# Optimization experiments

Measured on AMD Instinct MI355X. Metric: run time of the kernel, lower is better.

Reference implementation:

```python
import jax
import jax.numpy as jnp
from jax import lax

D_MODEL = 1024
BATCH = 2
SEQ = 16384
DEPTH = 4

GRID_W = 64
CTX_LEN = 256
HEAD_DIM = 64
N_BRANCH = 4
BRANCH_W = 256
A_WIDTH = 256
NA_HEADS = 4
NA_WIN_R = 8
NA_WIN_C = 16
GQA_Q_HEADS = 4
GQA_KV_HEADS = 2
GQA_GROUP = GQA_Q_HEADS // GQA_KV_HEADS
Q_BLOCK = 128
ROPE_THETA = 10000.0
RWKV_HEADS = 4
RW = RWKV_HEADS * HEAD_DIM
LORA_W = 64
LORA_A = 64
LORA_G = 128
RW_SHIFT = 3 * RW + LORA_W + LORA_A
D_FF = 2816
NORM_EPS = 1e-6
LN_X_EPS = 64e-5

COLS_A = 3 * A_WIDTH
COLS_NA = 3 * NA_HEADS * HEAD_DIM
COLS_GQA = (GQA_Q_HEADS + 2 * GQA_KV_HEADS) * HEAD_DIM
COLS_RW = RW_SHIFT + LORA_G
D_IN = COLS_A + COLS_NA + COLS_GQA + COLS_RW


def rmsnorm(x, g):
    xf = x.astype(jnp.float32)
    y = xf * lax.rsqrt(jnp.mean(xf * xf, axis=-1, keepdims=True) + NORM_EPS)
    return (y * g.astype(jnp.float32)).astype(x.dtype)


def modulate(h, shift, scale):
    return h * (1 + scale) + shift


def dwconv3(x, w):
    xp = jnp.pad(x, ((0, 0), (1, 1), (0, 0)))
    return xp[:, :-2] * w[0] + xp[:, 1:-1] * w[1] + xp[:, 2:] * w[2]


def to_heads(x, n_heads):
    b, t, _ = x.shape
    return x.reshape(b, t, n_heads, HEAD_DIM).transpose(0, 2, 1, 3)


def from_heads(x):
    b, h, t, d = x.shape
    return x.transpose(0, 2, 1, 3).reshape(b, t, h * d)


def axial_rope_tables(n_tok):
    t = jnp.arange(n_tok)
    row = (t // GRID_W).astype(jnp.float32)
    col = (t % GRID_W).astype(jnp.float32)
    n_freq = HEAD_DIM // 4
    inv_freq = ROPE_THETA ** (-jnp.arange(n_freq, dtype=jnp.float32) / n_freq)
    ang = jnp.concatenate([row[:, None] * inv_freq, col[:, None] * inv_freq], axis=-1)
    return jnp.cos(ang), jnp.sin(ang)


def apply_rope(x, cos, sin):
    xf = x.astype(jnp.float32).reshape(x.shape[:-1] + (HEAD_DIM // 2, 2))
    x1, x2 = xf[..., 0], xf[..., 1]
    out = jnp.stack([x1 * cos - x2 * sin, x1 * sin + x2 * cos], axis=-1)
    return out.reshape(x.shape).astype(x.dtype)


def grouped_attend(q, k, v):
    s = jnp.einsum('bngqd,bnkd->bngqk', q, k, preferred_element_type=jnp.float32)
    p = jax.nn.softmax(s, axis=-1).astype(v.dtype)
    return jnp.einsum('bngqk,bnkd->bngqd', p, v)


def mixer_a(z, w_conv):
    bg, cg, xin = z[..., :A_WIDTH], z[..., A_WIDTH:2 * A_WIDTH], z[..., 2 * A_WIDTH:]
    return bg * dwconv3(cg * xin, w_conv)


def na_tables(rows):
    wr = min(NA_WIN_R, rows)
    i = jnp.arange(rows)
    j = jnp.arange(GRID_W)
    rs = jnp.clip(i - wr // 2, 0, rows - wr)
    cs = jnp.clip(j - NA_WIN_C // 2, 0, GRID_W - NA_WIN_C)
    kr = rs[:, None] + jnp.arange(wr)
    kc = cs[:, None] + jnp.arange(NA_WIN_C)
    key_idx = kr[:, None, :, None] * GRID_W + kc[None, :, None, :]
    dr = kr - i[:, None] + (NA_WIN_R - 1)
    dc = kc - j[:, None] + (NA_WIN_C - 1)
    bias_idx = dr[:, None, :, None] * (2 * NA_WIN_C - 1) + dc[None, :, None, :]
    n_keys = wr * NA_WIN_C
    return key_idx.reshape(rows, GRID_W, n_keys), bias_idx.reshape(rows, GRID_W, n_keys)


def na_latent(q, k, v, kc, vc, bias_flat, key_idx, bias_idx):
    b, h, t, d = q.shape
    rows = t // GRID_W
    q_rows = jnp.moveaxis(q.reshape(b, h, rows, GRID_W, d), 2, 0)

    def one_row(args):
        q_row, kidx, bidx = args
        k_nb = jnp.take(k, kidx, axis=2)
        v_nb = jnp.take(v, kidx, axis=2)
        s_loc = jnp.einsum('bhqd,bhqkd->bhqk', q_row, k_nb, preferred_element_type=jnp.float32)
        s_loc = s_loc + bias_flat[:, bidx].astype(jnp.float32)
        s_ctx = jnp.einsum('bhqd,bhkd->bhqk', q_row, kc, preferred_element_type=jnp.float32)
        p = jax.nn.softmax(jnp.concatenate([s_loc, s_ctx], axis=-1), axis=-1).astype(v.dtype)
        nk = k_nb.shape[3]
        return (jnp.einsum('bhqk,bhqkd->bhqd', p[..., :nk], v_nb)
                + jnp.einsum('bhqk,bhkd->bhqd', p[..., nk:], vc))

    out = lax.map(one_row, (q_rows, key_idx, bias_idx))
    return jnp.moveaxis(out, 0, 2).reshape(b, h, t, d)


def mixer_b(zc, zl, na_bias, key_idx, bias_idx, with_ctx):
    scale = HEAD_DIM ** -0.5
    w = NA_HEADS * HEAD_DIM
    qc, kc, vc = to_heads(zc[..., :w], NA_HEADS), to_heads(zc[..., w:2 * w], NA_HEADS), to_heads(zc[..., 2 * w:], NA_HEADS)
    ql, kl, vl = to_heads(zl[..., :w], NA_HEADS), to_heads(zl[..., w:2 * w], NA_HEADS), to_heads(zl[..., 2 * w:], NA_HEADS)
    yl = na_latent(ql * scale, kl, vl, kc, vc, na_bias.reshape(NA_HEADS, -1), key_idx, bias_idx)
    yc = None
    if with_ctx:
        yc = from_heads(grouped_attend((qc * scale)[:, :, None], kc, vc)[:, :, 0])
    return yc, from_heads(yl)


def gqa_qkv(z, q_norm, k_norm):
    nq = GQA_Q_HEADS * HEAD_DIM
    nkv = GQA_KV_HEADS * HEAD_DIM
    q = rmsnorm(to_heads(z[..., :nq], GQA_Q_HEADS), q_norm) * HEAD_DIM ** -0.5
    k = rmsnorm(to_heads(z[..., nq:nq + nkv], GQA_KV_HEADS), k_norm)
    v = to_heads(z[..., nq + nkv:], GQA_KV_HEADS)
    return q, k, v


def mixer_c(zc, zl, q_norm, k_norm, cos, sin, with_ctx):
    qc, kc, vc = gqa_qkv(zc, q_norm, k_norm)
    ql, kl, vl = gqa_qkv(zl, q_norm, k_norm)
    ql = apply_rope(ql, cos, sin)
    kl = apply_rope(kl, cos, sin)
    k_all = jnp.concatenate([kl, kc], axis=2)
    v_all = jnp.concatenate([vl, vc], axis=2)
    b, _, t, d = ql.shape
    q_blocks = jnp.moveaxis(ql.reshape(b, GQA_KV_HEADS, GQA_GROUP, t // Q_BLOCK, Q_BLOCK, d), 3, 0)
    out = lax.map(lambda blk: grouped_attend(blk, k_all, v_all), q_blocks)
    yl = jnp.moveaxis(out, 0, 3).reshape(b, GQA_Q_HEADS, t, d)
    yc = None
    if with_ctx:
        lc = qc.shape[2]
        oc = grouped_attend(qc.reshape(b, GQA_KV_HEADS, GQA_GROUP, lc, d), kc, vc)
        yc = from_heads(oc.reshape(b, GQA_Q_HEADS, lc, d))
    return yc, from_heads(yl)


def rwkv_streams(z, mu, w0, w2, a0, a2, k_k, k_a, reverse):
    b, t, _ = z.shape
    zs = z[..., :RW_SHIFT]
    if reverse:
        nb = jnp.pad(zs[:, 1:], ((0, 0), (0, 1), (0, 0)))
    else:
        nb = jnp.pad(zs[:, :-1], ((0, 0), (1, 0), (0, 0)))
    zs = zs + mu * (nb - zs)
    r, k, v = zs[..., :RW], zs[..., RW:2 * RW], zs[..., 2 * RW:3 * RW]
    lw = zs[..., 3 * RW:3 * RW + LORA_W]
    la = zs[..., 3 * RW + LORA_W:]
    w_log = (w0 + jnp.tanh(lw) @ w2).astype(jnp.float32)
    w = jnp.exp(-jnp.exp(-jax.nn.softplus(-w_log) - 0.5))
    a = jax.nn.sigmoid(a0 + la @ a2)
    kk = (k * k_k).reshape(b, t, RWKV_HEADS, HEAD_DIM).astype(jnp.float32)
    kk = kk * lax.rsqrt(jnp.maximum(jnp.sum(kk * kk, axis=-1, keepdims=True), 1e-24))
    k = k * (1 + (a - 1) * k_a)
    shp = (b, t, RWKV_HEADS, HEAD_DIM)
    return r.reshape(shp), w.reshape(shp), k.reshape(shp), v.reshape(shp), kk, a.reshape(shp)


def rwkv_scan(s0, r, w, k, v, kk, a, reverse, emit):
    seq = tuple(jnp.moveaxis(u.astype(jnp.float32), 1, 0) for u in (r, w, k, v, kk, a))

    def step(s, inp):
        r_t, w_t, k_t, v_t, kk_t, a_t = inp
        sa = jnp.einsum('bhvk,bhk->bhv', s, kk_t)
        s = (s * w_t[:, :, None, :] - sa[..., None] * (kk_t * a_t)[:, :, None, :]
             + v_t[..., None] * k_t[:, :, None, :])
        return s, (jnp.einsum('bhvk,bhk->bhv', s, r_t) if emit else None)

    s, y = lax.scan(step, s0, seq, reverse=reverse)
    return s, (jnp.moveaxis(y, 0, 1) if emit else None)


def rwkv_bonus(streams, r_k):
    r, _, k, v, _, _ = streams
    return jnp.sum(r * k * r_k, axis=-1, keepdims=True) * v


def rwkv_readout(ys, bonus, lg, g2, ln_w, ln_b):
    y = ys[0] + ys[1]
    mean = jnp.mean(y, axis=-1, keepdims=True)
    var = jnp.mean(jnp.square(y - mean), axis=-1, keepdims=True)
    y = (y - mean) * lax.rsqrt(var + LN_X_EPS) * ln_w.reshape(RWKV_HEADS, HEAD_DIM) + ln_b.reshape(RWKV_HEADS, HEAD_DIM)
    y = y.astype(lg.dtype) + bonus[0] + bonus[1]
    b, t = lg.shape[:2]
    return y.reshape(b, t, RW) * (jax.nn.sigmoid(lg) @ g2)


def mixer_d(zc, zl, mu, w0, w2, a0, a2, k_k, k_a, r_k, g2, ln_w, ln_b, with_ctx):
    b = zl.shape[0]
    ys_l, bon_l, ys_c, bon_c = [], [], [], []
    for d in range(2):
        rev = d == 1
        sc = rwkv_streams(zc, mu[d], w0[d], w2[d], a0[d], a2[d], k_k, k_a, rev)
        sl = rwkv_streams(zl, mu[d], w0[d], w2[d], a0[d], a2[d], k_k, k_a, rev)
        s0 = jnp.zeros((b, RWKV_HEADS, HEAD_DIM, HEAD_DIM), jnp.float32)
        s_ctx, yc = rwkv_scan(s0, *sc, reverse=rev, emit=with_ctx)
        _, yl = rwkv_scan(s_ctx, *sl, reverse=rev, emit=True)
        ys_l.append(yl)
        bon_l.append(rwkv_bonus(sl, r_k))
        if with_ctx:
            ys_c.append(yc)
            bon_c.append(rwkv_bonus(sc, r_k))
    out_l = rwkv_readout(ys_l, bon_l, zl[..., RW_SHIFT:], g2, ln_w, ln_b)
    out_c = rwkv_readout(ys_c, bon_c, zc[..., RW_SHIFT:], g2, ln_w, ln_b) if with_ctx else None
    return out_c, out_l


def merge_branches(h, ys, w_branch, w_gate, b_gate, w_o):
    gates = jax.nn.sigmoid(h @ w_gate + b_gate)
    acc = gates[..., :D_MODEL] * (ys[0] @ w_branch[0])
    for i in range(1, N_BRANCH):
        acc = acc + gates[..., i * D_MODEL:(i + 1) * D_MODEL] * (ys[i] @ w_branch[i])
    return acc @ w_o


def conv_ffn(h, w_up, w_conv, w_down):
    u = dwconv3(h @ w_up, w_conv)
    return (u[..., :D_FF] * jax.nn.silu(u[..., D_FF:])) @ w_down


def setup_inputs(seed: int = 0) -> dict:
    key = jax.random.key(seed)
    ks = iter(jax.random.split(key, 40))
    L = DEPTH
    D = D_MODEL

    def nrm(shape, scale):
        return jax.random.normal(next(ks), shape, jnp.float32) * scale

    def unif(shape, lo, hi):
# ... rest of the reference not shown
```

## Files before the change

### kernel.hip

```cpp
#include <hip/hip_runtime.h>
#include <hip/hip_cooperative_groups.h>
#include <hip/hip_bf16.h>
#include <cstdio>
#include <cstdint>
#include <cmath>
namespace cg = cooperative_groups;

#define DI __device__ __forceinline__
#define LAS __attribute__((address_space(3)))
#define CAS4 __attribute__((address_space(4)))
typedef unsigned short bf16_t;
typedef short bf16x8 __attribute__((ext_vector_type(8)));
typedef float f32x4 __attribute__((ext_vector_type(4)));
typedef float f32x2 __attribute__((ext_vector_type(2)));
typedef float f32x16 __attribute__((ext_vector_type(16)));
typedef unsigned u32x4 __attribute__((ext_vector_type(4)));
typedef short s16x4 __attribute__((ext_vector_type(4)));
typedef __bf16 bf16x2_t __attribute__((ext_vector_type(2)));

constexpr int DM = 1024, TLAT = 16384, NLAT = 32768, CTXL = 256, NROW = 33280, NLAYER = 4;
constexpr int DIN = 3072, DFF = 2816;
constexpr int C_NAQ = 768, C_NAK = 1024, C_NAV = 1280, C_GQ = 1536, C_GK = 1792, C_GV = 1920;
constexpr int C_RR = 2048, C_RK = 2304, C_RV = 2560, C_LW = 2816, C_LA = 2880, C_LG = 2944;
constexpr float C2 = 0.125f * 1.4426950408889634f;
// ... 89 lines not shown
    PG8_WAIT_V(6); PG8_BAR;
    for (;;) {
        const bool has_next = S.next(ui + 1, nxt, ao_, bo_);
        const char* nA = has_next ? g.base + ao_ : cA; const char* nB = has_next ? g.base + bo_ : cB;
        const int nt = cur.nt;
        for (int t = 0; t < nt; t += 2) {
            const bool last = (t == nt - 2);
            const char* a1 = cA + (size_t)(t + 1) * kstep;
            const char* a2 = last ? nA : cA + (size_t)(t + 2) * kstep; const char* b2 = last ? nB : cB + (size_t)(t + 2) * kstep;
            const char* a3 = a2 + kstep; const char* b3 = b2 + kstep;
            PG8_LDB(B0, 0, 0); PG8_LDB(B1, 0, 1); PG8_SCHED; PG8_LDA(At, 0, 0); PG8_STAGE(PG8_SA(1, 1), a1 + hstepA, voffA);
            PG8_WAIT_V(8); PG8_WAIT_L(0); PG8_BAR; PG8_MMA(0, 0, At, B0); PG8_MMA(0, 1, At, B1); PG8_BAR; PG8_SCHED;
            PG8_LDA(At, 0, 1); PG8_STAGE(PG8_SB(0, 0), b2, voffB); PG8_STAGE(PG8_SB(0, 1), b2 + hstepB, voffB); PG8_STAGE(PG8_SA(0, 0), a2, voffA);
            PG8_WAIT_V(8); PG8_WAIT_L(0); PG8_BAR; PG8_MMA(1, 0, At, B0); PG8_MMA(1, 1, At, B1); PG8_BAR; PG8_SCHED;
            PG8_LDB(B0, 1, 0); PG8_LDB(B1, 1, 1); PG8_SCHED; PG8_LDA(At, 1, 0); PG8_STAGE(PG8_SA(0, 1), a2 + hstepA, voffA);
            PG8_WAIT_V(8); PG8_WAIT_L(0); PG8_BAR; PG8_MMA(0, 0, At, B0); PG8_MMA(0, 1, At, B1); PG8_BAR; PG8_SCHED;
            PG8_LDA(At, 1, 1); PG8_STAGE(PG8_SB(1, 0), b3, voffB); PG8_STAGE(PG8_SB(1, 1), b3 + hstepB, voffB); PG8_STAGE(PG8_SA(1, 0), a3, voffA);
            PG8_WAIT_V(8); PG8_WAIT_L(0); PG8_BAR; PG8_MMA(1, 0, At, B0); PG8_MMA(1, 1, At, B1); PG8_BAR; PG8_SCHED;
        }
        if (wr == 0) PG8_BAR;
        E(acc, cur, wr, wc, fr, fq);
        if (!has_next) break;
#pragma unroll
        for (int a = 0; a < 2; ++a)
#pragma unroll
            for (int b = 0; b < 2; ++b)
#pragma unroll
                for (int m = 0; m < 4; ++m)
#pragma unroll
                    for (int n = 0; n < 2; ++n) acc[a][b][m][n] = (f32x4){0.f, 0.f, 0.f, 0.f};
        cur = nxt; cA = nA; cB = nB; ++ui;
        if (wr == 1) PG8_BAR;
    }
    PG8_WAIT_V(0);
    PG8_BAR;
#undef PG8_SA
#undef PG8_SB
#undef PG8_STAGE
#undef PG8_LDA
#undef PG8_LDB
#undef PG8_MMA
#undef PG8_WAIT_V
#undef PG8_WAIT_L
#undef PG8_BAR
#undef PG8_SCHED
}

DI void xcd_tile(int L, int nM, int nN, int& pm, int& pn) {
    const int nwg = nM * nN; int wgid = L; { const int q = nwg / 8, r = nwg % 8, xcd = wgid % 8, off = wgid / 8; wgid = (xcd < r ? xcd * (q + 1) : r * (q + 1) + (xcd - r) * q) + off; }
    const int nig = 8 * nN, gid = wgid / nig, fm = gid * 8, gsz = (nM - fm) < 8 ? (nM - fm) : 8;
    pm = fm + ((wgid % nig) % gsz); pn = (wgid % nig) / gsz;
}
struct SchedPlain {
    int nM, nN, G, c, nt; long a0, b0; int lda, ldb;
    DI bool next(int i, Unit& u, long& a_off, long& b_off) const {
        const int L = i * G + c; if (L >= nM * nN) return false;
        xcd_tile(L, nM, nN, u.pm, u.pn); a_off = a0 + (long)u.pm * 256 * lda * 2; b_off = b0 + (long)u.pn * 256 * ldb * 2; u.nt = nt; u.kind = 0; return true; }
};
struct SchedMerge {
    int G, c, nrt;
    DI bool next(int i, Unit& u, long& a_off, long& b_off) const {
        const int L = (i >> 3) * G + c; if (L >= nrt * 4) return false;
        const int sub = i & 7; xcd_tile(L, nrt, 4, u.pm, u.pn); u.kind = sub;
        if (sub < 4) { a_off = (long)WS_YS + ((long)u.pm * 256 * 1024 + sub * 256) * 2; b_off = (long)(WS_W + W_BR) + ((long)u.pn * 256 * 1024 + sub * 256) * 2; u.nt = 4; }
        else { a_off = (long)WS_H + (long)u.pm * 256 * 1024 * 2; b_off = (long)(WS_W + W_GATE) + ((long)((u.pn * 4 + (sub - 4)) * 256) * 1024) * 2; u.nt = 16; }
        return true; }
};
struct SchedUp {
    int G, c, ntm;
    DI static void tile_seq(int tm, int& base, int& len, int& j) {
        if (tm < 67) { base = 0; len = TLAT; j = tm; } else if (tm < 134) { base = TLAT; len = TLAT; j = tm - 67; }
        else { const int x = tm - 134; base = NLAT + (x >> 1) * CTXL; len = CTXL; j = x & 1; } }
    DI bool next(int i, Unit& u, long& a_off, long& b_off) const {
        const int L = i * G + c; if (L >= ntm * 22) return false;
        xcd_tile(L, ntm, 22, u.pm, u.pn); int base, len, j; tile_seq(u.pm, base, len, j);
        a_off = (long)WS_H + ((long)(base + 248 * j - 1) * 1024) * 2; b_off = (long)(WS_W + W_UP) + (long)u.pn * 256 * 1024 * 2; u.nt = 16; u.kind = 0; return true; }
};

struct EpiStore {
    bf16_t* O; int ldc;
    DI void operator()(const f32x4 (&acc)[2][2][4][2], const Unit& u, int wr, int wc, int fr_in, int fq_in) const {
        int ln_; asm volatile("v_mbcnt_lo_u32_b32 %0, -1, 0\n\tv_mbcnt_hi_u32_b32 %0, -1, %0" : "=v"(ln_)); const int fr = ln_ & 15, fq = ln_ >> 4; (void)fr_in; (void)fq_in;
        const int row0 = u.pm * 256 + wr * 64 + fr, col0 = u.pn * 256 + wc * 32 + 8 * fq;
#pragma unroll
        for (int ai = 0; ai < 2; ++ai)
#pragma unroll
            for (int m = 0; m < 4; ++m) { bf16_t* rowp = O + (size_t)(row0 + ai * 128 + m * 16) * ldc + col0;
#pragma unroll
                for (int bj = 0; bj < 2; ++bj) { const f32x4 v0 = acc[ai][bj][m][0], v1 = acc[ai][bj][m][1];
                    u32x4 w; w.x = cvtpk(v0[0], v0[1]); w.y = cvtpk(v0[2], v0[3]); w.z = cvtpk(v1[0], v1[1]); w.w = cvtpk(v1[2], v1[3]);
                    *(u32x4*)(rowp + bj * 128) = w; } }
    }
};
struct EpiMerge {
    unsigned char* stash; const float* bgate; bf16_t* O;
    DI void operator()(const f32x4 (&acc)[2][2][4][2], const Unit& u, int wr, int wc, int fr_in, int fq_in) const {
        int ln_; asm volatile("v_mbcnt_lo_u32_b32 %0, -1, 0\n\tv_mbcnt_hi_u32_b32 %0, -1, %0" : "=v"(ln_)); const int fr = ln_ & 15, fq = ln_ >> 4; (void)fr_in; (void)fq_in;
        unsigned char* st = stash + (size_t)blockIdx.x * 524288;
        if (u.kind < 4) {
            unsigned char* pb = st + (size_t)u.kind * 131072 + (size_t)(wr * 64 + fr) * 512 + (wc * 32 + 8 * fq) * 2;
#pragma unroll
            for (int ai = 0; ai < 2; ++ai)
#pragma unroll
                for (int m = 0; m < 4; ++m)
#pragma unroll
                    for (int bj = 0; bj < 2; ++bj) { const f32x4 v0 = acc[ai][bj][m][0], v1 = acc[ai][bj][m][1];
                        u32x4 w; w.x = cvtpk(v0[0], v0[1]); w.y = cvtpk(v0[2], v0[3]); w.z = cvtpk(v1[0], v1[1]); w.w = cvtpk(v1[2], v1[3]);
                        *(u32x4*)(pb + (size_t)(ai * 128 + m * 16) * 512 + bj * 256) = w; }
            asm volatile("s_waitcnt vmcnt(0)" ::: "memory");
        } else {
// ... 407 lines not shown
  int ph = 0, nbar_ = 0;
#ifndef NBARX
#define NBARX 1
#endif
#ifndef SKIPMASK
#define SKIPMASK 0
#endif
#ifndef REPMASK
#define REPMASK 0
#endif
#define PHASE_BEGIN(id) if (ph >= lo && ph < hi && !((SKIPMASK >> (id)) & 1)) for (int rep_ = 0; rep_ < ((((REPMASK) >> (id)) & 1) ? 2 : 1); ++rep_) { const CAS4 Args* Ap_ = (const CAS4 Args*)__builtin_amdgcn_kernarg_segment_ptr(); asm volatile("" : "+s"(Ap_)); const CAS4 Args& A = *Ap_; \
  unsigned char* ws = A.ws; unsigned* ctl = (unsigned*)(ws + WS_CTL); float* MOD = (float*)(ws + WS_MOD); float* XC = (float*)(ws + WS_XC); float* BONUS = (float*)(ws + WS_BONUS); \
  bf16_t* H = (bf16_t*)(ws + WS_H); bf16_t* Z = (bf16_t*)(ws + WS_Z); bf16_t* YS = (bf16_t*)(ws + WS_YS); bf16_t* WAE = (bf16_t*)(ws + WS_WA); bf16_t* WAA = WAE + (size_t)2 * NROW * 256; float* YSC = (float*)(ws + WS_YSC); \
  (void)ctl; (void)MOD; (void)XC; (void)BONUS; (void)H; (void)Z; (void)YS; (void)WAE; (void)WAA; (void)YSC; \
  int tid; asm volatile("v_mbcnt_lo_u32_b32 %0, -1, 0\n\tv_mbcnt_hi_u32_b32 %0, -1, %0" : "=v"(tid)); tid += wave0_ * 64; const int lane = tid & 63, wave = __builtin_amdgcn_readfirstlane(tid >> 6); const int gw = bx * 8 + wave; (void)lane; (void)gw;
#define FRESH_TID(v) int v; asm volatile("v_mbcnt_lo_u32_b32 %0, -1, 0\n\tv_mbcnt_hi_u32_b32 %0, -1, %0" : "=v"(v)); v += wave0_ * 64;
#define PHASE_END } if (ph >= lo && ph + 1 < hi) { FRESH_TID(tb_) const CAS4 Args* Ab_ = (const CAS4 Args*)__builtin_amdgcn_kernarg_segment_ptr(); asm volatile("" : "+s"(Ab_)); for (int bi_ = 0; bi_ < NBARX; ++bi_) { ++nbar_; grid_barrier((unsigned*)(Ab_->ws + WS_CTL), (unsigned)nbar_ * (unsigned)G, tb_); } } ++ph;

  PHASE_BEGIN(0)
    {
      LAS float* sl = (LAS float*)(lds + 72 * 1024);
      for (int i = tid; i < 3 * 1024; i += NTHREADS) { const int s = i >> 10, k = i & 1023;
        const float c = (s < 2) ? A.in[I_C][s * 1024 + k] : A.in[I_CCTX][k]; sl[i] = c * sigmoidf_(c); }
      __syncthreads();
      LAS float* red = (LAS float*)(lds + 88 * 1024);
      for (int it = bx; it < NLAYER * 96; it += G) {
        const int l = it / 96, c0 = (it % 96) * 64;
        const float* wp = A.in[I_ADAW] + (size_t)l * 1024 * 6144 + c0 + lane;
        float a0 = 0.f, a1 = 0.f, a2 = 0.f;
        for (int k = wave * 128; k < wave * 128 + 128; ++k) { const float w = wp[(size_t)k * 6144]; a0 += sl[k] * w; a1 += sl[1024 + k] * w; a2 += sl[2048 + k] * w; }
        red[(wave * 3 + 0) * 64 + lane] = a0; red[(wave * 3 + 1) * 64 + lane] = a1; red[(wave * 3 + 2) * 64 + lane] = a2;
        __syncthreads();
        if (tid < 192) { const int s = tid >> 6, ln = tid & 63; float r = A.in[I_ADAB][l * 6144 + c0 + ln];
          for (int w = 0; w < 8; ++w) r += red[(w * 3 + s) * 64 + ln];
          MOD[((size_t)(l * 3 + s)) * 6144 + c0 + ln] = r; }
        __syncthreads();
      }
    }
    convert_weights(A, 0, lds, gw, NGW, wave, lane);
  PHASE_END

  PHASE_BEGIN(1)
    for (int row = gw; row < NROW; row += NGW) {
      const int s = (row < NLAT) ? (row >> 14) : 2;
      const float* xo = (row < NLAT) ? A.in[I_X] + (size_t)row * 1024 : A.in[I_CTX] + (size_t)(row - NLAT) * 1024;
      const float* md = MOD + (size_t)(0 * 3 + s) * 6144;
      row_phase(xo, nullptr, nullptr, nullptr, nullptr, H + (size_t)row * 1024, A.in[I_NMIXPRE], md, md + 1024, lane);
    }
  PHASE_END

  for (int l = 0; l < NLAYER; ++l) {
    PHASE_BEGIN(2)
      pg8::Gemm g{(const char*)ws, 1024, 1024};
      pg8::SchedPlain S{130, 12, G, bx, 16, (long)WS_H, (long)(WS_W + W_IN), 1024, 1024};
      pg8::EpiStore E{Z, DIN};
      pg8::gemm_phase<pg8::EpiStore, pg8::SchedPlain, false>(lds, g, S, E, tid);
    PHASE_END

    PHASE_BEGIN(3)
      if (rep_ == 0) {
        const float* qn = A.in[I_QNORM] + l * 64; const float* kn = A.in[I_KNORM] + l * 64;
        for (long idx = (long)bx * NTHREADS + tid; idx < (long)NROW * 48; idx += (long)G * NTHREADS) {
          const int part = (int)(idx & 7), h6 = (int)((idx >> 3) % 6), row = (int)(idx / 48);
          bf16_t* p = Z + (size_t)row * DIN + C_GQ + 64 * h6 + 8 * part;
          float f[8]; unpack8(*(const u32x4*)p, f);
          float ss = 0.f;
#pragma unroll
          for (int i = 0; i < 8; ++i) ss += f[i] * f[i];
          ss = red8(ss);
          const float rs = __builtin_amdgcn_rsqf(ss * (1.f / 64.f) + 1e-6f);
          const bool isq = h6 < 4; const float* nw = isq ? qn : kn; const float scl = isq ? C2 : 1.f;
#pragma unroll
          for (int i = 0; i < 8; ++i) f[i] = f[i] * rs * nw[8 * part + i] * scl;
          if (row < NLAT) {
            const int t = row & (TLAT - 1); const float gr = (float)(t >> 6), gc = (float)(t & 63);
#pragma unroll
            for (int pp = 0; pp < 4; ++pp) { const int pi = 4 * part + pp;
              const float invf = exp2f(-(float)(pi & 15) * (13.287712379549449f / 16.f));
              const float ang = (pi < 16 ? gr : gc) * invf; const float cs = __cosf(ang), sn = __sinf(ang);
              const float x1 = f[2 * pp], x2 = f[2 * pp + 1]; f[2 * pp] = x1 * cs - x2 * sn; f[2 * pp + 1] = x1 * sn + x2 * cs; }
          }
          *(u32x4*)p = pack8(f);
        }
      }
      {
        FRESH_TID(tid)
        const float* cw = A.in[I_CONVA] + l * 3 * 256;
        for (long idx = (long)bx * NTHREADS + tid; idx < (long)NROW * 32; idx += (long)G * NTHREADS) {
          const int g8 = (int)(idx & 31), row = (int)(idx >> 5); int t, len; row_seq(row, t, len);
          const bf16_t* zr = Z + (size_t)row * DIN;
          if (rep_ == 0) { bf16_t* qp = Z + (size_t)row * DIN + C_NAQ + 8 * g8; float f[8]; unpack8(*(const u32x4*)qp, f);
#pragma unroll
            for (int i = 0; i < 8; ++i) f[i] *= C2;
            *(u32x4*)qp = pack8(f); }
          float bg[8], c0[8], x0[8], c1[8], x1[8], c2[8], x2[8];
          unpack8(*(const u32x4*)(zr + 8 * g8), bg);
          unpack8(*(const u32x4*)(zr + 256 + 8 * g8), c1); unpack8(*(const u32x4*)(zr + 512 + 8 * g8), x1);
          if (t > 0) { unpack8(*(const u32x4*)(zr - DIN + 256 + 8 * g8), c0); unpack8(*(const u32x4*)(zr - DIN + 512 + 8 * g8), x0); }
          else {
#pragma unroll
            for (int i = 0; i < 8; ++i) { c0[i] = 0.f; x0[i] = 0.f; } }
          if (t < len - 1) { unpack8(*(const u32x4*)(zr + DIN + 256 + 8 * g8), c2); unpack8(*(const u32x4*)(zr + DIN + 512 + 8 * g8), x2); }
          else {
#pragma unroll
            for (int i = 0; i < 8; ++i) { c2[i] = 0.f; x2[i] = 0.f; } }
          float o[8];
#pragma unroll
          for (int i = 0; i < 8; ++i) { const int c = 8 * g8 + i; o[i] = bg[i] * (cw[c] * (c0[i] * x0[i]) + cw[256 + c] * (c1[i] * x1[i]) + cw[512 + c] * (c2[i] * x2[i])); }
          *(u32x4*)(YS + (size_t)row * 1024 + 8 * g8) = pack8(o);
        }
      }
      {
        FRESH_TID(tid)
        const int ln = tid & 63, wv = __builtin_amdgcn_readfirstlane(tid >> 6), d = wv >> 2, nq = wv & 3, r32 = ln & 31, hi = ln >> 5;
        LAS unsigned char* AT = lds;
        const float* mu = A.in[I_MU] + (size_t)l * 2 * 896;
        bf16x8 Bf[2][2][4]; float bias0[2], bias1[2];
#pragma unroll
        for (int nt = 0; nt < 2; ++nt) {
          const int c = 64 * nq + 32 * nt + r32;
          bias0[nt] = A.in[I_W0][(l * 2 + d) * 256 + c]; bias1[nt] = A.in[I_A0][(l * 2 + d) * 256 + c];
#pragma unroll
          for (int ks = 0; ks < 4; ++ks) { float f0[8], f1[8];
#pragma unroll
            for (int i = 0; i < 8; ++i) { const size_t o = ((size_t)(l * 2 + d) * 64 + 16 * ks + 8 * hi + i) * 256 + c; f0[i] = A.in[I_W2][o]; f1[i] = A.in[I_A2][o]; }
            Bf[0][nt][ks] = __builtin_bit_cast(bf16x8, pack8(f0)); Bf[1][nt][ks] = __builtin_bit_cast(bf16x8, pack8(f1)); }
        }
        for (int tile = bx; tile < 520; tile += G) {
          const int R0 = tile * 64;
          __syncthreads();
          for (int i = tid; i < 2 * 64 * 16; i += NTHREADS) {
            const int dd = i >> 10, rem = i & 1023, r = rem >> 4, j8 = (rem & 15) * 8, row = R0 + r; int t, len; row_seq(row, t, len);
            const int nb = dd ? t + 1 : t - 1; const bool nv = (nb >= 0) && (nb < len);
            float zc[8], zn[8];
            unpack8(*(const u32x4*)(Z + (size_t)row * DIN + C_LW + j8), zc);
            if (nv) unpack8(*(const u32x4*)(Z + (size_t)(row + (dd ? 1 : -1)) * DIN + C_LW + j8), zn);
            else {
#pragma unroll
              for (int e = 0; e < 8; ++e) zn[e] = 0.f; }
            const f32x4 m0 = *(const f32x4*)(mu + dd * 896 + 768 + j8), m1 = *(const f32x4*)(mu + dd * 896 + 768 + j8 + 4);
            float v[8];
#pragma unroll
            for (int e = 0; e < 8; ++e) { v[e] = zc[e] + (e < 4 ? m0[e] : m1[e - 4]) * (zn[e] - zc[e]); if (j8 < 64) v[e] = 1.f - 2.f * __builtin_amdgcn_rcpf(__builtin_amdgcn_exp2f(2.8853900817779268f * v[e]) + 1.f); }
            *(LAS u32x4*)(AT + ((dd * 2 + (j8 >> 6)) * 64 + r) * 144 + (j8 & 63) * 2) = pack8(v);
          }
          __syncthreads();
          f32x16 acc[2][2][2];
#pragma unroll
          for (int m = 0; m < 2; ++m)
#pragma unroll
            for (int mt = 0; mt < 2; ++mt)
#pragma unroll
              for (int nt = 0; nt < 2; ++nt) acc[m][mt][nt] = f32x16{};
#pragma unroll
          for (int m = 0; m < 2; ++m)
#pragma unroll
            for (int mt = 0; mt < 2; ++mt)
#pragma unroll
              for (int ks = 0; ks < 4; ++ks) {
                const bf16x8 af = *(const LAS bf16x8*)(AT + ((d * 2 + m) * 64 + 32 * mt + r32) * 144 + (16 * ks + 8 * hi) * 2);
#pragma unroll
                for (int nt = 0; nt < 2; ++nt) acc[m][mt][nt] = __builtin_amdgcn_mfma_f32_32x32x16_bf16(af, Bf[m][nt][ks], acc[m][mt][nt], 0, 0, 0);
              }
#pragma unroll
// ... 83 lines not shown
        f32x2 Sa = (f32x2){0.f, 0.f}, Sb = (f32x2){0.f, 0.f};
        for (int cc = 0; cc < 520; ++cc) {
          if (wave >= 4) {
            if (cc + 2 < 520) SCAN_LOAD(cc + 2, RB);
            if (cc + 1 < 520) SCAN_PREP(cc + 1, RA);
            if (cc > 0) SCAN_YOUT(cc - 1);
#pragma unroll
            for (int i = 0; i < 8; ++i) RA[i] = RB[i];
          } else {
            const LAS float* sbuf = buf + (cc & 1) * (6 * 32 * 64) + 4 * kg;
            LAS float* yb = ybuf + (cc & 1) * 2048 + (4 * wave + rsub) * 4 + (kg >> 2);
            f32x4 W4 = *(const LAS f32x4*)(sbuf + 0 * 2048), K4 = *(const LAS f32x4*)(sbuf + 1 * 2048), B4 = *(const LAS f32x4*)(sbuf + 2 * 2048),
                  P4 = *(const LAS f32x4*)(sbuf + 3 * 2048), R4 = *(const LAS f32x4*)(sbuf + 4 * 2048);
            float vv = sbuf[5 * 2048 - 4 * kg + vrow];
            f32x4 Rp = R4;
#pragma unroll
            for (int st = 0; st < 32; ++st) {
              const int sn = (st + 1) & 31;
              const LAS float* sp = sbuf + sn * 64;
              const f32x4 W4n = *(const LAS f32x4*)(sp + 0 * 2048), K4n = *(const LAS f32x4*)(sp + 1 * 2048), B4n = *(const LAS f32x4*)(sp + 2 * 2048),
                          P4n = *(const LAS f32x4*)(sp + 3 * 2048), R4n = *(const LAS f32x4*)(sp + 4 * 2048);
              const float vvn = sp[5 * 2048 - 4 * kg + vrow];
              f32x2 p = Sa * (f32x2){K4[0], K4[1]}; p = __builtin_elementwise_fma(Sb, (f32x2){K4[2], K4[3]}, p);
              float sa = p[0] + p[1];
              if (st > 0) {
                f32x2 q = Sa * (f32x2){Rp[0], Rp[1]}; q = __builtin_elementwise_fma(Sb, (f32x2){Rp[2], Rp[3]}, q);
                float yq = q[0] + q[1]; yq += DPPF(yq, 0xB1); yq += DPPF(yq, 0x4E);
                yb[(st - 1) * 64] = yq;
              }
              sa = allreduce16(sa);
              const f32x2 vv2 = (f32x2){vv, vv}, nsa = (f32x2){-sa, -sa};
              f32x2 ta = __builtin_elementwise_fma(nsa, (f32x2){B4[0], B4[1]}, vv2 * (f32x2){P4[0], P4[1]});
              f32x2 tb = __builtin_elementwise_fma(nsa, (f32x2){B4[2], B4[3]}, vv2 * (f32x2){P4[2], P4[3]});
              Sa = __builtin_elementwise_fma(Sa, (f32x2){W4[0], W4[1]}, ta);
              Sb = __builtin_elementwise_fma(Sb, (f32x2){W4[2], W4[3]}, tb);
              Rp = R4;
              W4 = W4n; K4 = K4n; B4 = B4n; P4 = P4n; R4 = R4n; vv = vvn;
            }
            { f32x2 q = Sa * (f32x2){Rp[0], Rp[1]}; q = __builtin_elementwise_fma(Sb, (f32x2){Rp[2], Rp[3]}, q);
              float yq = q[0] + q[1]; yq += DPPF(yq, 0xB1); yq += DPPF(yq, 0x4E);
              yb[31 * 64] = yq; }
          }
          __syncthreads();
        }
        if (wave >= 4) SCAN_YOUT(519);
        __syncthreads();
#undef SCAN_LOAD
#undef SCAN_YOUT
#undef SCAN_PREP
#undef SCAN_RLO
      }
#endif
#ifndef NO_ATTN
      if (rep_ == 0 || REP_ATTN) {
        FRESH_TID(tid)
        volatile LAS unsigned* misc = (volatile LAS unsigned*)(lds + 92 * 1024);
        const float* nab = A.in[I_NABIAS] + (size_t)l * 4 * 465;
        for (;;) {
          __syncthreads();
          if (tid == 0) misc[0] = atomicAdd(ctl + 64 + 64 * l + 32 * rep_, 1u);
          __syncthreads();
          int u = (int)misc[0];
          if (l == NLAYER - 1 && u >= 1024) u += 16;
          if (u >= 1296) break;
          if (u >= 1040) {
            LAS float* SG = (LAS float*)lds;
            const int R0 = (u - 1040) * 130;
            for (int i = tid; i < 130 * 16; i += NTHREADS) { const int r = i >> 4, j8 = (i & 15) * 8; float f[8];
              unpack8(*(const u32x4*)(Z + (size_t)(R0 + r) * DIN + C_LG + j8), f);
#pragma unroll
              for (int e = 0; e < 8; ++e) f[e] = sigmoidf_(f[e]);
              *(LAS f32x4*)(SG + r * 128 + j8) = (f32x4){f[0], f[1], f[2], f[3]}; *(LAS f32x4*)(SG + r * 128 + j8 + 4) = (f32x4){f[4], f[5], f[6], f[7]}; }
            const int half = tid >> 8, c = tid & 255;
            float g2c[128];
#pragma unroll
            for (int j = 0; j < 128; ++j) g2c[j] = A.in[I_G2][((size_t)l * 128 + j) * 256 + c];
            __syncthreads();
            for (int r = half; r < 130; r += 2) {
              const LAS f32x4* sp = (const LAS f32x4*)(SG + r * 128);
              float gate = 0.f;
#pragma unroll
              for (int j4 = 0; j4 < 32; ++j4) { const f32x4 x = sp[j4]; gate += x[0] * g2c[4 * j4] + x[1] * g2c[4 * j4 + 1] + x[2] * g2c[4 * j4 + 2] + x[3] * g2c[4 * j4 + 3]; }
              YS[(size_t)(R0 + r) * 1024 + 768 + c] = (bf16_t)(cvtpk(gate, 0.f) & 0xffffu);
            }
            continue;
          }
          attn_body::TileMap tm; attn_body::NaInfo na{0, 0};
          const bf16_t *Qp, *Kp, *Vp; bf16_t* Op; int mode = 0;
          if (u < 512) {
            const int qb = u & 63, g2 = (u >> 6) & 1, kvh = (u >> 7) & 1, b = u >> 8, h = kvh * 2 + g2;
            tm = {256, b * TLAT, NLAT + b * CTXL, 260};
            const size_t q0 = (size_t)b * TLAT + qb * 256;
            Qp = Z + q0 * DIN + C_GQ + 64 * h; Kp = Z + C_GK + 64 * kvh; Vp = Z + C_GV + 64 * kvh; Op = YS + q0 * 1024 + 512 + 64 * h;
          } else if (u < 1024) {
            const int v = u - 512, ig = v & 63, h = (v >> 6) & 3, b = v >> 8, i0 = 4 * ig;
            int rmin = min(max(i0 - 4, 0), 248), rmax = min(max(i0 + 3 - 4, 0), 248) + 7;
            if (((rmax - rmin + 1) & 1) != 0) { if (rmax < 255) ++rmax; else --rmin; }
            tm = {4, NLAT + b * CTXL, b * TLAT + 64 * rmin, 4 + (rmax - rmin + 1)};
            na = {i0, rmin}; mode = 1;
            if (tid < 512) ((LAS float*)(lds + attn_body::LDS_BIAS))[tid] = (tid < 465) ? nab[h * 465 + tid] * LOG2E : 0.f;
            const size_t q0 = (size_t)b * TLAT + i0 * 64;
            Qp = Z + q0 * DIN + C_NAQ + 64 * h; Kp = Z + C_NAK + 64 * h; Vp = Z + C_NAV + 64 * h; Op = YS + q0 * 1024 + 256 + 64 * h;
          } else {
            const int v = u - 1024, isna = v >> 3, h = v & 3, b = (v >> 2) & 1;
            const size_t q0 = (size_t)NLAT + b * CTXL;
            tm = {4, NLAT + b * CTXL, 0, 4};
            if (isna) { Qp = Z + q0 * DIN + C_NAQ + 64 * h; Kp = Z + C_NAK + 64 * h; Vp = Z + C_NAV + 64 * h; Op = YS + q0 * 1024 + 256 + 64 * h; }
            else { Qp = Z + q0 * DIN + C_GQ + 64 * h; Kp = Z + C_GK + 64 * (h >> 1); Vp = Z + C_GV + 64 * (h >> 1); Op = YS + q0 * 1024 + 512 + 64 * h; }
          }
#ifndef NO_M1
          if (mode) { FRESH_TID(t1_) attn_body::attn_unit<1, 8>(Qp, Kp, Vp, Op, tm, na, (char*)lds_raw, t1_); }
#endif
#ifndef NO_M0
          if (!mode) { FRESH_TID(t0_) attn_body::attn_unit<0, 8>(Qp, Kp, Vp, Op, tm, na, (char*)lds_raw, t0_); }
#endif
        }
      }
#endif
    PHASE_END

    PHASE_BEGIN(5)
      {
        const int half = tid >> 8, c = tid & 255, hh = c >> 6;
        const float lnw = A.in[I_LNW][l * 256 + c], lnb = A.in[I_LNB][l * 256 + c];
        const float mv0 = A.in[I_MU][(size_t)(l * 2 + 0) * 896 + 512 + c], mv1 = A.in[I_MU][(size_t)(l * 2 + 1) * 896 + 512 + c];
        for (int tile = bx; tile < 256; tile += G) {
          const int R0 = tile * 130;
#pragma unroll 2
          for (int r = half; r < 130; r += 2) {
            const int row = R0 + r; int t, len; row_seq(row, t, len);
            const float y = YSC[((size_t)0 * NROW + row) * 256 + c] + YSC[((size_t)1 * NROW + row) * 256 + c];
            const bf16_t* zr = Z + (size_t)row * DIN + C_RV + c;
            const float zv = bf2f(zr[0]), zp = (t > 0) ? bf2f(zr[-DIN]) : 0.f, zq = (t < len - 1) ? bf2f(zr[DIN]) : 0.f;
            const float b0 = BONUS[((size_t)0 * NROW + row) * 4 + hh], b1 = BONUS[((size_t)1 * NROW + row) * 4 + hh];
            const float gate = bf2f(YS[(size_t)row * 1024 + 768 + c]);
            const float mean = wave_sum(y, lane) * (1.f / 64.f); const float dv = y - mean; const float var = wave_sum(dv * dv, lane) * (1.f / 64.f);
            const float yn = dv * __builtin_amdgcn_rsqf(var + 64e-5f) * lnw + lnb;
            const float v0 = zv + mv0 * (zp - zv), v1 = zv + mv1 * (zq - zv);
            const float bon = b0 * v0 + b1 * v1;
            YS[(size_t)row * 1024 + 768 + c] = (bf16_t)(cvtpk((yn + bon) * gate, 0.f) & 0xffffu);
          }
        }
      }
    PHASE_END

    PHASE_BEGIN(6)
      pg8::Gemm g{(const char*)ws, 1024, 1024};
      pg8::SchedMerge S{G, bx, (l == NLAYER - 1) ? 128 : 130};
      pg8::EpiMerge E{ws + WS_PSCR, A.in[I_BGATE] + (size_t)l * 4096, (bf16_t*)(ws + WS_ACCM)};
      pg8::gemm_phase<pg8::EpiMerge, pg8::SchedMerge, false>(lds, g, S, E, tid);
    PHASE_END

    PHASE_BEGIN(7)
      pg8::Gemm g{(const char*)ws, 1024, 1024};
      pg8::SchedPlain S{(l == NLAYER - 1) ? 128 : 130, 4, G, bx, 16, (long)WS_ACCM, (long)(WS_W + W_O), 1024, 1024};
      pg8::EpiStore E{(bf16_t*)(ws + WS_MBUF), 1024};
      pg8::gemm_phase<pg8::EpiStore, pg8::SchedPlain, false>(lds, g, S, E, tid);
    PHASE_END

    PHASE_BEGIN(8)
      for (int vb_ = bx; vb_ < 256; vb_ += G)
      row_phase_blk((l == 0) ? A.in[I_X] : (const float*)A.out, (l == 0) ? A.in[I_CTX] : (const float*)XC, A.out, XC, (const bf16_t*)(ws + WS_MBUF),
                    MOD + (size_t)l * 3 * 6144, 2 * 1024, A.in[I_NMIXPOST] + l * 1024, H, A.in[I_NFFNPRE] + l * 1024, MOD + (size_t)l * 3 * 6144, 3 * 1024, 4 * 1024, vb_, wave, lane);
    PHASE_END

    PHASE_BEGIN(9)
      pg8::Gemm g{(const char*)ws, 1024, 1024};
      pg8::SchedUp S{G, bx, (l == NLAYER - 1) ? 134 : 138};
      pg8::EpiConvGlu E{(bf16_t*)(ws + WS_G), A.in[I_FCONV] + (size_t)l * 3 * 5632};
      pg8::gemm_phase<pg8::EpiConvGlu, pg8::SchedUp, true>(lds, g, S, E, tid);
    PHASE_END

    PHASE_BEGIN(10)
      pg8::Gemm g{(const char*)ws, DFF, DFF};
      pg8::SchedPlain S{(l == NLAYER - 1) ? 128 : 130, 4, G, bx, 44, (long)WS_G, (long)(WS_W + W_DN), DFF, DFF};
      pg8::EpiStore E{(bf16_t*)(ws + WS_F), 1024};
      pg8::gemm_phase<pg8::EpiStore, pg8::SchedPlain, false>(lds, g, S, E, tid);
    PHASE_END

    PHASE_BEGIN(11)
      for (int vb_ = bx; vb_ < 256; vb_ += G)
      row_phase_blk((const float*)A.out, (const float*)XC, A.out, XC, (const bf16_t*)(ws + WS_F),
                    MOD + (size_t)l * 3 * 6144, 5 * 1024, A.in[I_NFFNPOST] + l * 1024, (l < NLAYER - 1) ? H : (bf16_t*)nullptr, A.in[I_NMIXPRE] + ((l + 1) & 3) * 1024,
                    MOD + (size_t)((l + 1) & 3) * 3 * 6144, 0, 1024, vb_, wave, lane);
      if (l < NLAYER - 1) convert_weights(A, l + 1, lds, gw, NGW, wave, lane);
    PHASE_END
  }
}

constexpr int LDS_BYTES = 147456;
constexpr int NPHASES = 2 + NLAYER * 10;
extern "C" void kernel_launch(void* const* d_in, const int* in_sizes, int n_in, void* d_out, int out_size, void* d_ws, size_t ws_size, hipStream_t stream) {
  static int grid = 0;
  if (grid == 0) {
    int dev = 0, cus = 0, per_cu = 0;
    hipGetDevice(&dev);
    hipDeviceGetAttribute(&cus, hipDeviceAttributeMultiprocessorCount, dev);
    if (hipFuncSetAttribute((const void*)fwd_megakernel, hipFuncAttributeMaxDynamicSharedMemorySize, LDS_BYTES) != hipSuccess) fprintf(stderr, "kernel_launch: hipFuncSetAttribute failed\n");
    hipOccupancyMaxActiveBlocksPerMultiprocessor(&per_cu, (const void*)fwd_megakernel, NTHREADS, LDS_BYTES);
    (void)hipGetLastError();
    if (per_cu < 1) per_cu = 1;
    grid = cus;
    if (n_in != 33 || ws_size < WS_END) fprintf(stderr, "kernel_launch: unexpected n_in %d or ws %zu\n", n_in, ws_size);
  }
  (void)hipMemsetAsync((char*)d_ws + WS_CTL, 0, 4096, stream);
  Args a{};
  for (int i = 0; i < 33; ++i) a.in[i] = (const float*)d_in[i];
  a.out = (float*)d_out; a.ws = (unsigned char*)d_ws; a.ph_lo = 0; a.ph_hi = NPHASES;
  void* args[] = {&a};
  hipError_t e = hipLaunchCooperativeKernel((const void*)fwd_megakernel, dim3(grid), dim3(NTHREADS), args, LDS_BYTES, stream);
  if (e != hipSuccess) fprintf(stderr, "cooperative launch failed: %s (grid %d)\n", hipGetErrorString(e), grid);
}
```

Baseline: 13.52 ms.

## Split input projection so its first columns overlap with branch work on a subset of blocks

```diff
diff --git a/kernel.hip b/kernel.hip
--- a/kernel.hip
+++ b/kernel.hip
@@ -165,10 +165,10 @@
     pm = fm + ((wgid % nig) % gsz); pn = (wgid % nig) / gsz;
 }
 struct SchedPlain {
-    int nM, nN, G, c, nt; long a0, b0; int lda, ldb;
+    int nM, nN, G, c, nt; long a0, b0; int lda, ldb, pn0;
     DI bool next(int i, Unit& u, long& a_off, long& b_off) const {
         const int L = i * G + c; if (L >= nM * nN) return false;
-        xcd_tile(L, nM, nN, u.pm, u.pn); a_off = a0 + (long)u.pm * 256 * lda * 2; b_off = b0 + (long)u.pn * 256 * ldb * 2; u.nt = nt; u.kind = 0; return true; }
+        xcd_tile(L, nM, nN, u.pm, u.pn); u.pn += pn0; a_off = a0 + (long)u.pm * 256 * lda * 2; b_off = b0 + (long)u.pn * 256 * ldb * 2; u.nt = nt; u.kind = 0; return true; }
 };
 struct SchedMerge {
     int G, c, nrt;
@@ -682,64 +682,12 @@
   for (int l = 0; l < NLAYER; ++l) {
     PHASE_BEGIN(2)
       pg8::Gemm g{(const char*)ws, 1024, 1024};
-      pg8::SchedPlain S{130, 12, G, bx, 16, (long)WS_H, (long)(WS_W + W_IN), 1024, 1024};
+      pg8::SchedPlain S{130, 5, G, bx, 16, (long)WS_H, (long)(WS_W + W_IN), 1024, 1024, 7};
       pg8::EpiStore E{Z, DIN};
       pg8::gemm_phase<pg8::EpiStore, pg8::SchedPlain, false>(lds, g, S, E, tid);
     PHASE_END
 
     PHASE_BEGIN(3)
-      if (rep_ == 0) {
-        const float* qn = A.in[I_QNORM] + l * 64; const float* kn = A.in[I_KNORM] + l * 64;
-        for (long idx = (long)bx * NTHREADS + tid; idx < (long)NROW * 48; idx += (long)G * NTHREADS) {
-          const int part = (int)(idx & 7), h6 = (int)((idx >> 3) % 6), row = (int)(idx / 48);
-          bf16_t* p = Z + (size_t)row * DIN + C_GQ + 64 * h6 + 8 * part;
-          float f[8]; unpack8(*(const u32x4*)p, f);
-          float ss = 0.f;
-#pragma unroll
-          for (int i = 0; i < 8; ++i) ss += f[i] * f[i];
-          ss = red8(ss);
-          const float rs = __builtin_amdgcn_rsqf(ss * (1.f / 64.f) + 1e-6f);
-          const bool isq = h6 < 4; const float* nw = isq ? qn : kn; const float scl = isq ? C2 : 1.f;
-#pragma unroll
-          for (int i = 0; i < 8; ++i) f[i] = f[i] * rs * nw[8 * part + i] * scl;
-          if (row < NLAT) {
-            const int t = row & (TLAT - 1); const float gr = (float)(t >> 6), gc = (float)(t & 63);
-#pragma unroll
-            for (int pp = 0; pp < 4; ++pp) { const int pi = 4 * part + pp;
-              const float invf = exp2f(-(float)(pi & 15) * (13.287712379549449f / 16.f));
-              const float ang = (pi < 16 ? gr : gc) * invf; const float cs = __cosf(ang), sn = __sinf(ang);
-              const float x1 = f[2 * pp], x2 = f[2 * pp + 1]; f[2 * pp] = x1 * cs - x2 * sn; f[2 * pp + 1] = x1 * sn + x2 * cs; }
-          }
-          *(u32x4*)p = pack8(f);
-        }
-      }
-      {
-        FRESH_TID(tid)
-        const float* cw = A.in[I_CONVA] + l * 3 * 256;
-        for (long idx = (long)bx * NTHREADS + tid; idx < (long)NROW * 32; idx += (long)G * NTHREADS) {
-          const int g8 = (int)(idx & 31), row = (int)(idx >> 5); int t, len; row_seq(row, t, len);
-          const bf16_t* zr = Z + (size_t)row * DIN;
-          if (rep_ == 0) { bf16_t* qp = Z + (size_t)row * DIN + C_NAQ + 8 * g8; float f[8]; unpack8(*(const u32x4*)qp, f);
-#pragma unroll
-            for (int i = 0; i < 8; ++i) f[i] *= C2;
-            *(u32x4*)qp = pack8(f); }
-          float bg[8], c0[8], x0[8], c1[8], x1[8], c2[8], x2[8];
-          unpack8(*(const u32x4*)(zr + 8 * g8), bg);
-          unpack8(*(const u32x4*)(zr + 256 + 8 * g8), c1); unpack8(*(const u32x4*)(zr + 512 + 8 * g8), x1);
-          if (t > 0) { unpack8(*(const u32x4*)(zr - DIN + 256 + 8 * g8), c0); unpack8(*(const u32x4*)(zr - DIN + 512 + 8 * g8), x0); }
-          else {
-#pragma unroll
-            for (int i = 0; i < 8; ++i) { c0[i] = 0.f; x0[i] = 0.f; } }
-          if (t < len - 1) { unpack8(*(const u32x4*)(zr + DIN + 256 + 8 * g8), c2); unpack8(*(const u32x4*)(zr + DIN + 512 + 8 * g8), x2); }
-          else {
-#pragma unroll
-            for (int i = 0; i < 8; ++i) { c2[i] = 0.f; x2[i] = 0.f; } }
-          float o[8];
-#pragma unroll
-          for (int i = 0; i < 8; ++i) { const int c = 8 * g8 + i; o[i] = bg[i] * (cw[c] * (c0[i] * x0[i]) + cw[256 + c] * (c1[i] * x1[i]) + cw[512 + c] * (c2[i] * x2[i])); }
-          *(u32x4*)(YS + (size_t)row * 1024 + 8 * g8) = pack8(o);
-        }
-      }
       {
         FRESH_TID(tid)
         const int ln = tid & 63, wv = __builtin_amdgcn_readfirstlane(tid >> 6), d = wv >> 2, nq = wv & 3, r32 = ln & 31, hi = ln >> 5;
@@ -929,6 +877,74 @@
       }
 #endif
 #ifndef NO_ATTN
+      if (bx >= 64) {
+        {
+          FRESH_TID(tid)
+          pg8::Gemm g{(const char*)ws, 1024, 1024};
+          pg8::SchedPlain S{130, 7, 192, bx - 64, 16, (long)WS_H, (long)(WS_W + W_IN), 1024, 1024, 0};
+          pg8::EpiStore E{Z, DIN};
+          pg8::gemm_phase<pg8::EpiStore, pg8::SchedPlain, false>(lds, g, S, E, tid);
+        }
+        { FRESH_TID(tb1_) grid_barrier(ctl + 16, 192u * (unsigned)(2 * l + 1), tb1_); }
+      {
+        const float* qn = A.in[I_QNORM] + l * 64; const float* kn = A.in[I_KNORM] + l * 64;
+        for (long idx = (long)(bx - 64) * NTHREADS + tid; idx < (long)NROW * 48; idx += (long)192 * NTHREADS) {
+          const int part = (int)(idx & 7), h6 = (int)((idx >> 3) % 6), row = (int)(idx / 48);
+          bf16_t* p = Z + (size_t)row * DIN + C_GQ + 64 * h6 + 8 * part;
+          float f[8]; unpack8(*(const u32x4*)p, f);
+          float ss = 0.f;
+#pragma unroll
+          for (int i = 0; i < 8; ++i) ss += f[i] * f[i];
+          ss = red8(ss);
+          const float rs = __builtin_amdgcn_rsqf(ss * (1.f / 64.f) + 1e-6f);
+          const bool isq = h6 < 4; const float* nw = isq ? qn : kn; const float scl = isq ? C2 : 1.f;
+#pragma unroll
+          for (int i = 0; i < 8; ++i) f[i] = f[i] * rs * nw[8 * part + i] * scl;
+          if (row < NLAT) {
+            const int t = row & (TLAT - 1); const float gr = (float)(t >> 6), gc = (float)(t & 63);
+#pragma unroll
+            for (int pp = 0; pp < 4; ++pp) { const int pi = 4 * part + pp;
+              const float invf = exp2f(-(float)(pi & 15) * (13.287712379549449f / 16.f));
+              const float ang = (pi < 16 ? gr : gc) * invf; const float cs = __cosf(ang), sn = __sinf(ang);
+              const float x1 = f[2 * pp], x2 = f[2 * pp + 1]; f[2 * pp] = x1 * cs - x2 * sn; f[2 * pp + 1] = x1 * sn + x2 * cs; }
+          }
+          *(u32x4*)p = pack8(f);
+        }
+      }
+      {
+        FRESH_TID(tid)
+        const float* cw = A.in[I_CONVA] + l * 3 * 256;
+        for (long idx = (long)(bx - 64) * NTHREADS + tid; idx < (long)NROW * 32; idx += (long)192 * NTHREADS) {
+          const int g8 = (int)(idx & 31), row = (int)(idx >> 5); int t, len; row_seq(row, t, len);
+          const bf16_t* zr = Z + (size_t)row * DIN;
+          { bf16_t* qp = Z + (size_t)row * DIN + C_NAQ + 8 * g8; float f[8]; unpack8(*(const u32x4*)qp, f);
+#pragma unroll
+            for (int i = 0; i < 8; ++i) f[i] *= C2;
+            *(u32x4*)qp = pack8(f); }
+          float bg[8], c0[8], x0[8], c1[8], x1[8], c2[8], x2[8];
+          unpack8(*(const u32x4*)(zr + 8 * g8), bg);
+          unpack8(*(const u32x4*)(zr + 256 + 8 * g8), c1); unpack8(*(const u32x4*)(zr + 512 + 8 * g8), x1);
+          if (t > 0) { unpack8(*(const u32x4*)(zr - DIN + 256 + 8 * g8), c0); unpack8(*(const u32x4*)(zr - DIN + 512 + 8 * g8), x0); }
+          else {
+#pragma unroll
+            for (int i = 0; i < 8; ++i) { c0[i] = 0.f; x0[i] = 0.f; } }
+          if (t < len - 1) { unpack8(*(const u32x4*)(zr + DIN + 256 + 8 * g8), c2); unpack8(*(const u32x4*)(zr + DIN + 512 + 8 * g8), x2); }
+          else {
+#pragma unroll
+            for (int i = 0; i < 8; ++i) { c2[i] = 0.f; x2[i] = 0.f; } }
+          float o[8];
+#pragma unroll
+          for (int i = 0; i < 8; ++i) { const int c = 8 * g8 + i; o[i] = bg[i] * (cw[c] * (c0[i] * x0[i]) + cw[256 + c] * (c1[i] * x1[i]) + cw[512 + c] * (c2[i] * x2[i])); }
+          *(u32x4*)(YS + (size_t)row * 1024 + 8 * g8) = pack8(o);
+        }
+      }
+        { FRESH_TID(tb2_) grid_barrier(ctl + 16, 192u * (unsigned)(2 * l + 2), tb2_); }
+      } else {
+        FRESH_TID(tw_)
+        if (tw_ == 0) { while (__hip_atomic_load(ctl + 16, __ATOMIC_RELAXED, __HIP_MEMORY_SCOPE_AGENT) < 192u * (unsigned)(2 * l + 2)) __builtin_amdgcn_s_sleep(2);
+          __builtin_amdgcn_fence(__ATOMIC_ACQUIRE, "agent"); }
+        __syncthreads();
+      }
       if (rep_ == 0 || REP_ATTN) {
         FRESH_TID(tid)
         volatile LAS unsigned* misc = (volatile LAS unsigned*)(lds + 92 * 1024);
@@ -1030,7 +1046,7 @@
 
     PHASE_BEGIN(7)
       pg8::Gemm g{(const char*)ws, 1024, 1024};
-      pg8::SchedPlain S{(l == NLAYER - 1) ? 128 : 130, 4, G, bx, 16, (long)WS_ACCM, (long)(WS_W + W_O), 1024, 1024};
+      pg8::SchedPlain S{(l == NLAYER - 1) ? 128 : 130, 4, G, bx, 16, (long)WS_ACCM, (long)(WS_W + W_O), 1024, 1024, 0};
       pg8::EpiStore E{(bf16_t*)(ws + WS_MBUF), 1024};
       pg8::gemm_phase<pg8::EpiStore, pg8::SchedPlain, false>(lds, g, S, E, tid);
     PHASE_END
@@ -1050,7 +1066,7 @@
 
     PHASE_BEGIN(10)
       pg8::Gemm g{(const char*)ws, DFF, DFF};
-      pg8::SchedPlain S{(l == NLAYER - 1) ? 128 : 130, 4, G, bx, 44, (long)WS_G, (long)(WS_W + W_DN), DFF, DFF};
+      pg8::SchedPlain S{(l == NLAYER - 1) ? 128 : 130, 4, G, bx, 44, (long)WS_G, (long)(WS_W + W_DN), DFF, DFF, 0};
       pg8::EpiStore E{(bf16_t*)(ws + WS_F), 1024};
       pg8::gemm_phase<pg8::EpiStore, pg8::SchedPlain, false>(lds, g, S, E, tid);
     PHASE_END
```

Measured after the change: 13.23 ms. 2.2% less time.
